# Performance work log

Measured on AMD Instinct MI355X. Metric: run time of the kernel, lower is better.

## Reference

```python
"""Two-layer interleaved hybrid decoder trunk (causal).

Layer i uses token mixer (i mod 2): mixer 0 = LongNet-style dilated sliding-window
attention (three (window, dilation) head groups merged by softmax denominators),
mixer 1 = LFM2-style gated short convolution. Each layer is a single pre-RMSNorm
sub-layer: one combined input projection produces the mixer's columns, the query
columns of a 4-head cross-attention into 256 memory tokens, and a Mamba-style SiLU
gate path; the concatenated [mixer | memory] branch output is gated and sent through
one output projection, then added to the residual stream. A final RMSNorm follows.

Inputs:  x (BATCH, SEQ, D_MODEL) f32, mem (BATCH, 256, D_MODEL) f32,
         positions (BATCH, SEQ) int32, plus per-layer parameters.
Output:  (BATCH, SEQ, D_MODEL).
"""
import jax, jax.numpy as jnp
from jax import lax

D_MODEL = 1024
BATCH = 8
SEQ = 2048
DEPTH = 2

HEAD_DIM = 64
ROT_DIM = HEAD_DIM // 4
ROPE_THETA = 500000.0
DIL_GROUPS = ((128, 1), (512, 4), (2048, 16))
N_GROUPS = len(DIL_GROUPS)
HEADS_PER_GROUP = 8
GROUP_WIDTH = HEADS_PER_GROUP * HEAD_DIM
BLOCK = 128
N_MEM = 256
MEM_HEADS = 4
MEM_WIDTH = MEM_HEADS * HEAD_DIM
CONV_WIDTH = D_MODEL
CONV_K = 3
N_MIXERS = 2
N_ATTN_LAYERS = (DEPTH + 1) // 2
N_CONV_LAYERS = DEPTH // 2
BRANCH_A = GROUP_WIDTH + MEM_WIDTH
BRANCH_B = CONV_WIDTH + MEM_WIDTH
IN_A = 3 * N_GROUPS * GROUP_WIDTH + MEM_WIDTH + BRANCH_A
IN_B = 3 * CONV_WIDTH + MEM_WIDTH + BRANCH_B
EPS = 1e-6


def rms_norm(x, g):
    xf = x.astype(jnp.float32)
    y = xf * lax.rsqrt(jnp.mean(xf * xf, axis=-1, keepdims=True) + EPS)
    return (y * g.astype(jnp.float32)).astype(x.dtype)


def partial_rope(t, positions):
    half = ROT_DIM // 2
    inv_freq = ROPE_THETA ** (-jnp.arange(half, dtype=jnp.float32) * (2.0 / ROT_DIM))
    ang = positions.astype(jnp.float32)[:, :, None] * inv_freq
    cos = jnp.cos(ang)[:, :, None, :]
    sin = jnp.sin(ang)[:, :, None, :]
    tr = t[..., :ROT_DIM].astype(jnp.float32)
    t1, t2 = tr[..., :half], tr[..., half:]
    rot = jnp.concatenate([t1 * cos - t2 * sin, t2 * cos + t1 * sin], axis=-1)
    return jnp.concatenate([rot.astype(t.dtype), t[..., ROT_DIM:]], axis=-1)


def dilated_window_attention(q, k, v, window, dilation):
    """Causal dilated sliding window: query t attends to t, t-d, t-2d, ..., t-window.
    Keys are gathered by stride: positions sharing t mod d form a stream, and inside
    each stream the pattern is a plain causal window of window//d back, computed on
    banded blocks (previous block + current block).
    q, k, v: (B, S, H, Dh). Returns normalised output (B, S, H, Dh) f32 and
    log softmax denominator (B, S, H) f32."""
    b, s, h, dh = q.shape
    n_stream = s // dilation
    span = window // dilation
    nb = -(-n_stream // BLOCK)
    lp = nb * BLOCK

    def to_streams(t):
        t = t.reshape(b, n_stream, dilation, h, dh).transpose(0, 2, 1, 3, 4)
        return jnp.pad(t, ((0, 0), (0, 0), (0, lp - n_stream), (0, 0), (0, 0)))

    def banded(t):
        t = jnp.pad(t, ((0, 0), (0, 0), (BLOCK, 0), (0, 0), (0, 0)))
        t = t.reshape(b, dilation, nb + 1, BLOCK, h, dh)
        return jnp.concatenate([t[:, :, :-1], t[:, :, 1:]], axis=3)

    qb = to_streams(q).reshape(b, dilation, nb, BLOCK, h, dh)
    kb = banded(to_streams(k))
    vb = banded(to_streams(v))

    scores = jnp.einsum('brnqhd,brnkhd->brnhqk', qb, kb).astype(jnp.float32) * (dh ** -0.5)
    qi = jnp.arange(BLOCK)[:, None]
    kj = jnp.arange(2 * BLOCK)[None, :]
    blk = jnp.arange(nb)[:, None, None]
    dist = qi + BLOCK - kj
    kpos = blk * BLOCK + kj - BLOCK
    valid = (dist >= 0) & (dist <= span) & (kpos >= 0)
    scores = jnp.where(valid[None, None, :, None], scores, -jnp.inf)
    lse = jax.nn.logsumexp(scores, axis=-1)
    p = jnp.exp(scores - lse[..., None])
    out = jnp.einsum('brnhqk,brnkhd->brnqhd', p.astype(vb.dtype), vb).astype(jnp.float32)

    out = out.reshape(b, dilation, lp, h, dh)[:, :, :n_stream]
    out = out.transpose(0, 2, 1, 3, 4).reshape(b, s, h, dh)
    lse = lse.transpose(0, 1, 2, 4, 3).reshape(b, dilation, lp, h)[:, :, :n_stream]
    lse = lse.transpose(0, 2, 1, 3).reshape(b, s, h)
    return out, lse


def memory_cross_attention(qm, mem_n, w_mem_kv):
    b, s, _ = qm.shape
    kv = mem_n @ w_mem_kv
    km, vm = jnp.split(kv, 2, axis=-1)
    km = km.reshape(b, N_MEM, MEM_HEADS, HEAD_DIM)
    vm = vm.reshape(b, N_MEM, MEM_HEADS, HEAD_DIM)
    qh = qm.reshape(b, s, MEM_HEADS, HEAD_DIM)
    scores = jnp.einsum('bshd,bmhd->bhsm', qh, km).astype(jnp.float32) * (HEAD_DIM ** -0.5)
    p = jax.nn.softmax(scores, axis=-1)
    out = jnp.einsum('bhsm,bmhd->bshd', p.astype(vm.dtype), vm)
    return out.reshape(b, s, MEM_WIDTH)


def dilated_attention_layer(hn, positions, mem_n, w_in, w_mem_kv, w_out):
    b, s, _ = hn.shape
    gw = N_GROUPS * GROUP_WIDTH
    proj = hn @ w_in
    q, k, v, qm, z = jnp.split(proj, [gw, 2 * gw, 3 * gw, 3 * gw + MEM_WIDTH], axis=-1)
    n_heads = N_GROUPS * HEADS_PER_GROUP
    q = partial_rope(q.reshape(b, s, n_heads, HEAD_DIM), positions)
    k = partial_rope(k.reshape(b, s, n_heads, HEAD_DIM), positions)
    v = v.reshape(b, s, n_heads, HEAD_DIM)
    outs, lses = [], []
    for g, (window, dilation) in enumerate(DIL_GROUPS):
        sl = slice(g * HEADS_PER_GROUP, (g + 1) * HEADS_PER_GROUP)
        o, l = dilated_window_attention(q[:, :, sl], k[:, :, sl], v[:, :, sl], window, dilation)
        outs.append(o)
        lses.append(l)
    wts = jax.nn.softmax(jnp.stack(lses, axis=0), axis=0)
    mix = jnp.sum(wts[..., None] * jnp.stack(outs, axis=0), axis=0)
    mix = mix.reshape(b, s, GROUP_WIDTH).astype(hn.dtype)
    mem_out = memory_cross_attention(qm, mem_n, w_mem_kv)
    y = jnp.concatenate([mix, mem_out], axis=-1) * jax.nn.silu(z)
    return y @ w_out


def short_conv_layer(hn, mem_n, w_in, conv_w, w_mem_kv, w_out):
    c = CONV_WIDTH
    proj = hn @ w_in
    bg, cg, u, qm, z = jnp.split(proj, [c, 2 * c, 3 * c, 3 * c + MEM_WIDTH], axis=-1)
    conv = lax.conv_general_dilated(
        cg * u, conv_w[:, None, :].astype(u.dtype),
        window_strides=(1,), padding=((CONV_K - 1, 0),),
        dimension_numbers=('NWC', 'WIO', 'NWC'), feature_group_count=c)
    mix = bg * conv
    mem_out = memory_cross_attention(qm, mem_n, w_mem_kv)
    y = jnp.concatenate([mix, mem_out], axis=-1) * jax.nn.silu(z)
    return y @ w_out


def setup_inputs(seed: int = 0) -> dict:
    key = jax.random.key(seed)
    ks = jax.random.split(key, 14)
    f32 = jnp.float32

    def nrm(k, shape, fan_in):
        return jax.random.normal(k, shape, f32) * (fan_in ** -0.5)

    x = jax.random.normal(ks[0], (BATCH, SEQ, D_MODEL), f32)
    mem = jax.random.normal(ks[1], (BATCH, N_MEM, D_MODEL), f32)
    offset = jax.random.randint(ks[2], (BATCH, 1), 0, 1024, dtype=jnp.int32)
    positions = offset + jnp.arange(SEQ, dtype=jnp.int32)[None, :]
    norm_g = 1.0 + 0.05 * jax.random.normal(ks[3], (DEPTH, D_MODEL), f32)
    mem_norm_g = 1.0 + 0.05 * jax.random.normal(ks[4], (DEPTH, D_MODEL), f32)
    w_mem_kv = nrm(ks[5], (DEPTH, D_MODEL, 2 * MEM_WIDTH), D_MODEL)
    attn_w_in = nrm(ks[6], (N_ATTN_LAYERS, D_MODEL, IN_A), D_MODEL)
    attn_w_out = nrm(ks[7], (N_ATTN_LAYERS, BRANCH_A, D_MODEL), BRANCH_A)
    conv_w_in = nrm(ks[8], (N_CONV_LAYERS, D_MODEL, IN_B), D_MODEL)
    conv_w = nrm(ks[9], (N_CONV_LAYERS, CONV_K, CONV_WIDTH), CONV_K)
    conv_w_out = nrm(ks[10], (N_CONV_LAYERS, BRANCH_B, D_MODEL), BRANCH_B)
    final_g = 1.0 + 0.05 * jax.random.normal(ks[11], (D_MODEL,), f32)
    return {"x": x, "mem": mem, "positions": positions, "norm_g": norm_g,
            "mem_norm_g": mem_norm_g, "w_mem_kv": w_mem_kv,
            "attn_w_in": attn_w_in, "attn_w_out": attn_w_out,
            "conv_w_in": conv_w_in, "conv_w": conv_w, "conv_w_out": conv_w_out,
            "final_g": final_g}


def reference(x, mem, positions, norm_g, mem_norm_g, w_mem_kv, attn_w_in, attn_w_out,
              conv_w_in, conv_w, conv_w_out, final_g):
    h = x
    for i in range(DEPTH):
        j = i // N_MIXERS
        hn = rms_norm(h, norm_g[i])
        mem_n = rms_norm(mem, mem_norm_g[i])
        if i % N_MIXERS == 0:
            delta = dilated_attention_layer(hn, positions, mem_n, attn_w_in[j],
                                            w_mem_kv[i], attn_w_out[j])
        else:
            delta = short_conv_layer(hn, mem_n, conv_w_in[j], conv_w[j],
                                     w_mem_kv[i], conv_w_out[j])
        h = h + delta
    return rms_norm(h, final_g)
```

## Files before the change

kernel.hip:

```cpp
#include <hip/hip_runtime.h>
#include <hip/hip_cooperative_groups.h>
#include <cstdio>
#include <cstdint>
namespace cg = cooperative_groups;
#ifndef MK_PER_PHASE
#define MK_PER_PHASE 0
#endif
#define PROBE_PH (-1)
#define PROBE_SYNC 0
#define REPS(k) ((k) == PROBE_PH ? 2 : 1)
namespace pg8 {
#define PG8_LAS __attribute__((address_space(3)))
typedef unsigned short bf16_t;
typedef short bf16x8 __attribute__((ext_vector_type(8)));
typedef float f32x4 __attribute__((ext_vector_type(4)));
typedef unsigned u32x4 __attribute__((ext_vector_type(4)));
constexpr int BM = 256, BK = 64, HALF = 128, HTB = HALF * BK * 2  , STAGE_BYTES = 8 * HTB, NXCD = 8, WGM = 8;

__host__ __device__ __forceinline__ int lds_byte(int r, int c) { const int st = (r >> 4) * 2 + (c >> 5), rr = r & 15, cc = c & 31, ob = rr * 64 + cc * 2; return st * 1024 + (ob ^ (((ob >> 9) & 1) << 5)); }
__host__ __device__ __forceinline__ void stage_rc(int b, int& R, int& C) { const int st = b / 1024, sb = b % 1024, swz = sb ^ (((sb >> 9) & 1) << 5); R = (st >> 1) * 16 + swz / 64; C = (st & 1) * 32 + (swz % 64) / 2; }
__host__ __device__ __forceinline__ int perm32(int rho) { const int n = rho >> 4, i = rho & 15; return 8 * (i >> 2) + 4 * n + (i & 3); }

struct Unit { int pm, pn; };
struct Gemm { const bf16_t* A; const bf16_t* Bt; int M, N, K; };
// ... 212 lines not shown
#pragma unroll
                    for (int n = 0; n < 2; ++n) acc[a][b][m][n] = (f32x4){0.f, 0.f, 0.f, 0.f};
        cur = nxt; cA = nA; cB = nB; ++ui;
        if constexpr (ALIGN_EPI) { if (wr == 1) PG8_BAR; }
    }
    PG8_WAIT_V(0);
    if constexpr (!ALIGN_EPI) { if (wr == 0) PG8_BAR; }
    PG8_BAR;
    if constexpr (Epi::AFTER_DRAIN) { E.fused(acc, cur, wr, wc, fr, fq, lds, wid, lane); S.done(cur); }
#undef PG8_SA
#undef PG8_SB
#undef PG8_STAGE
#undef PG8_LDA
#undef PG8_LDB
#undef PG8_MMA
#undef PG8_WAIT_V
#undef PG8_WAIT_L
#undef PG8_BAR
#undef PG8_SCHED
}
}
constexpr int NB = 8, SEQ = 2048, DM = 1024, MT = NB * SEQ;
constexpr int INA = 5632, INB = 4608, BRA = 768, BRB = 1280, NMEM = 256, MEMROWS = NB * NMEM, KVW = 512;
constexpr float RMS_EPS = 1e-6f;
constexpr size_t MiB = 1u << 20;
constexpr size_t WS_WINA = 1 * MiB, WS_WINB = 12 * MiB, WS_WOA = 21 * MiB, WS_WOB = 23 * MiB, WS_WKV = 26 * MiB;
constexpr size_t WS_KV = 28 * MiB;
constexpr size_t WS_LSE = 32 * MiB;
constexpr size_t WS_ROPE = 34 * MiB;
constexpr size_t WS_SSQ = 35 * MiB;
constexpr size_t WS_HN = 36 * MiB;
constexpr size_t WS_MEMN = 68 * MiB;
constexpr size_t WS_PROJ = 76 * MiB;
constexpr size_t WS_H1B = 220 * MiB;
constexpr size_t WS_END = 252 * MiB;
static_assert(WS_PROJ + (size_t)MT * INA * 2 <= WS_END && WS_PROJ + (size_t)MT * INB * 2 <= WS_H1B && WS_HN + (size_t)MT * BRB * 2 <= WS_PROJ, "d_ws map");

#define LAS __attribute__((address_space(3)))
typedef unsigned short bf16;
typedef unsigned u32x4 __attribute__((ext_vector_type(4)));
typedef unsigned u32x2 __attribute__((ext_vector_type(2)));
typedef float f32x4 __attribute__((ext_vector_type(4)));
typedef short bf16x8 __attribute__((ext_vector_type(8)));
constexpr int NTHR = 512, NWAVES = 8;
constexpr int LDS_BYTES = 147456;
constexpr int MISC_OFF = 131072 + 320;
constexpr size_t WS_CTL = 0, CTL_ZERO_BYTES = 65536;
constexpr int CW_BAR = 1024;

__device__ __forceinline__ unsigned f2bf(float f) { unsigned u = __builtin_bit_cast(unsigned, f); return (u + 0x7fffu + ((u >> 16) & 1u)) >> 16; }
__device__ __forceinline__ unsigned pk2(float lo, float hi) { return f2bf(lo) | (f2bf(hi) << 16); }
__device__ __forceinline__ float bflo(unsigned w) { return __builtin_bit_cast(float, w << 16); }
__device__ __forceinline__ float bfhi(unsigned w) { return __builtin_bit_cast(float, w & 0xffff0000u); }
__device__ __forceinline__ float wave_sum(float v) {
#pragma unroll
    for (int o = 1; o < 64; o <<= 1) v += __shfl_xor(v, o);
    return v;
}
__device__ __forceinline__ float silu(float z) { return z / (1.0f + __expf(-z)); }

__device__ __forceinline__ void p0_transpose_item(const float* W, int K, int N, bf16* WT, const float* g, LAS float* scr, int item, int lane) {
    const int nblk = N / 32, kb = item / nblk, nb = item % nblk, k0 = 64 * kb, n0 = 32 * nb;
#pragma unroll 8
    for (int i = 0; i < 32; ++i) { const int kk = 2 * i + (lane >> 5); float v = W[(size_t)(k0 + kk) * N + n0 + (lane & 31)]; if (g) v *= g[k0 + kk]; scr[kk * 33 + (lane & 31)] = v; }
    asm volatile("s_waitcnt lgkmcnt(0)" ::: "memory");
    const int c = lane & 7;
#pragma unroll
    for (int j = 0; j < 4; ++j) { const int n = (lane >> 3) + 8 * j; const LAS float* s = scr + (8 * c) * 33 + n;
        u32x4 o; o.x = pk2(s[0 * 33], s[1 * 33]); o.y = pk2(s[2 * 33], s[3 * 33]); o.z = pk2(s[4 * 33], s[5 * 33]); o.w = pk2(s[6 * 33], s[7 * 33]);
        *(u32x4*)(WT + (size_t)(n0 + n) * K + k0 + 8 * c) = o; }
    asm volatile("s_waitcnt lgkmcnt(0)" ::: "memory");
}
__device__ __forceinline__ void rms_row_to_bf16(const float* xrow, const float* g, bf16* orow, int lane) {
    const f32x4* xr = (const f32x4*)xrow + lane; const f32x4* gr = (const f32x4*)g + lane;
    f32x4 v[4]; float s = 0.f;
#pragma unroll
    for (int j = 0; j < 4; ++j) { v[j] = xr[64 * j]; s += (v[j].x * v[j].x + v[j].y * v[j].y) + (v[j].z * v[j].z + v[j].w * v[j].w); }
    const float r = 1.0f / sqrtf(wave_sum(s) * (1.f / DM) + RMS_EPS);
    unsigned long long* o8 = (unsigned long long*)orow + lane;
#pragma unroll
    for (int j = 0; j < 4; ++j) { const f32x4 gg = gr[64 * j]; o8[64 * j] = (unsigned long long)pk2(v[j].x * r * gg.x, v[j].y * r * gg.y) | ((unsigned long long)pk2(v[j].z * r * gg.z, v[j].w * r * gg.w) << 32); }
}

constexpr int KROWB = 144, VROWB = 544, LDS_KOFF = 0, LDS_VOFF = 256 * KROWB, ATT_LDS = LDS_VOFF + 64 * VROWB;
template <bool WIN>
__device__ __forceinline__ void attn_core(const LAS unsigned char* Kl, const LAS unsigned char* Vl, int q0, bf16x8 qf0, bf16x8 qf1, bool firstblk, int wave, int fr, int fq, f32x4 (&o)[4], float& lse2) {
    constexpr int NT = WIN ? 9 : 16, NK = WIN ? 5 : 8;
    const int kb0 = WIN ? q0 : 0;
    f32x4 s[NT];
#pragma unroll
    for (int t = 0; t < NT; ++t) {
        const LAS unsigned char* kp = Kl + (kb0 + 16 * t + fr) * KROWB + fq * 16;
        const bf16x8 a0 = *(const LAS bf16x8*)kp, a1 = *(const LAS bf16x8*)(kp + 64);
        f32x4 z = (f32x4){0.f, 0.f, 0.f, 0.f};
        z = __builtin_amdgcn_mfma_f32_16x16x32_bf16(a0, qf0, z, 0, 0, 0);
        s[t] = __builtin_amdgcn_mfma_f32_16x16x32_bf16(a1, qf1, z, 0, 0, 0);
    }
    if (WIN) {
        const int dd = fr - 4 * fq; const float NEG = -INFINITY;
#pragma unroll
        for (int i = 0; i < 4; ++i) { if (dd - i > 0) s[0][i] = NEG; if (dd - i < 0) s[NT - 1][i] = NEG; }
        if (firstblk) {
#pragma unroll
            for (int t = 0; t < NT - 1; ++t) if (wave + t < 8) s[t] = (f32x4){NEG, NEG, NEG, NEG};
        }
    }
    float m = s[0][0];
#pragma unroll
    for (int t = 0; t < NT; ++t) m = fmaxf(fmaxf(m, fmaxf(s[t][0], s[t][1])), fmaxf(s[t][2], s[t][3]));
    m = fmaxf(m, __shfl_xor(m, 16)); m = fmaxf(m, __shfl_xor(m, 32));
    float sum = 0.f;
#pragma unroll
    for (int t = 0; t < NT; ++t) {
#pragma unroll
        for (int i = 0; i < 4; ++i) { s[t][i] = __builtin_amdgcn_exp2f(s[t][i] - m); sum += s[t][i]; } }
    sum += __shfl_xor(sum, 16); sum += __shfl_xor(sum, 32);
    lse2 = m + __builtin_log2f(sum);
    bf16x8 pf[NK];
#pragma unroll
    for (int k = 0; k < NK; ++k) { u32x4 w; w.x = pg8::cvt_pk_bf16(s[2 * k][0], s[2 * k][1]); w.y = pg8::cvt_pk_bf16(s[2 * k][2], s[2 * k][3]);
        if (2 * k + 1 < NT) { w.z = pg8::cvt_pk_bf16(s[2 * k + 1][0], s[2 * k + 1][1]); w.w = pg8::cvt_pk_bf16(s[2 * k + 1][2], s[2 * k + 1][3]); } else { w.z = 0u; w.w = 0u; }
        pf[k] = __builtin_bit_cast(bf16x8, w); }
    const float inv = 1.0f / sum;
#pragma unroll
    for (int dt = 0; dt < 4; ++dt) {
        f32x4 acc = (f32x4){0.f, 0.f, 0.f, 0.f};
#pragma unroll
        for (int k = 0; k < NK; ++k) {
            const LAS unsigned char* vp = Vl + (16 * dt + fr) * VROWB + (kb0 + 32 * k + 4 * fq) * 2;
            const u32x2 lo = *(const LAS u32x2*)vp, hi = *(const LAS u32x2*)(vp + 32);
            const bf16x8 vf = __builtin_bit_cast(bf16x8, (u32x4){lo.x, lo.y, hi.x, hi.y});
            acc = __builtin_amdgcn_mfma_f32_16x16x32_bf16(vf, pf[k], acc, 0, 0, 0);
        }
        o[dt] = acc * inv;
    }
}
template <class RowOff>
__device__ __forceinline__ void attn_stage(LAS unsigned char* Kl, LAS unsigned char* Vl, const bf16* Kg, const bf16* Vg, const RowOff& rowoff, int tid) {
    u32x4 kv[4], vv[4];
#pragma unroll
    for (int i = 0; i < 4; ++i) { const int c = tid + NTHR * i, row = c >> 3, ch = c & 7; const size_t off = rowoff(row) + ch * 8;
        kv[i] = *(const u32x4*)(Kg + off); vv[i] = *(const u32x4*)(Vg + off); }
#pragma unroll
    for (int i = 0; i < 4; ++i) { const int c = tid + NTHR * i, row = c >> 3, ch = c & 7;
        *(LAS u32x4*)(Kl + row * KROWB + ch * 16) = kv[i];
#pragma unroll
        for (int j = 0; j < 8; ++j) { const unsigned w = vv[i][j >> 1]; *(LAS unsigned short*)(Vl + (ch * 8 + j) * VROWB + row * 2) = (unsigned short)((j & 1) ? (w >> 16) : (w & 0xffffu)); } }
}

#define RLX_AGENT __ATOMIC_RELAXED, __HIP_MEMORY_SCOPE_AGENT
#define XB_TMO      128
#define XB_XCNT(j)  (256  + 64 * (j))
#define XB_XSUB(j)  (1280 + 64 * (j))
#define XB_XGEN(j)  (2304 + 64 * (j))
#define XB_TOP      3328
#define XB_TOPGEN   3392
#define XCD_BAR_WORDS 3456
#define XB_SPIN_CAP (1u << 18)

__device__ __forceinline__ unsigned xb_ld(unsigned* p)              { return __hip_atomic_load(p, __ATOMIC_RELAXED, __HIP_MEMORY_SCOPE_AGENT); }
__device__ __forceinline__ unsigned xb_add(unsigned* p, unsigned v) { return __hip_atomic_fetch_add(p, v, __ATOMIC_RELAXED, __HIP_MEMORY_SCOPE_AGENT); }
__device__ __forceinline__ unsigned xb_xcc_id() { return (unsigned)__builtin_amdgcn_s_getreg((3 << 11) | 20) & 0xFu; }
#define XB_SPIN(cond, bar) do { unsigned _sp = 0; while (cond) { __builtin_amdgcn_s_sleep(1); \
    if ((++_sp & 255u) == 0u) { if (xb_ld(&(bar)[XB_TMO])) break; if (_sp > XB_SPIN_CAP) { atomicAdd(&(bar)[XB_TMO], 1u); break; } } } } while (0)

struct XcdBarrier {
    unsigned* bar; unsigned x;
    volatile LAS unsigned* st;
};

__device__ __forceinline__ XcdBarrier xcd_barrier_post(unsigned* bar, volatile LAS unsigned* st) {
    XcdBarrier b; b.bar = bar; b.x = xb_xcc_id(); b.st = st;
    if (threadIdx.x == 0) (void)xb_add(&bar[XB_XCNT(b.x)], 1u);
    return b;
}
__device__ __forceinline__ void xcd_barrier_complete(unsigned* bar, unsigned x, unsigned& nloc, unsigned& nx) {
    const unsigned G = gridDim.x * gridDim.y * gridDim.z;
    unsigned sum, cnt, mine, sp = 0u;
    for (;;) {
        sum = 0u; cnt = 0u; mine = 0u;
#pragma unroll
        for (unsigned j = 0; j < 16; ++j) { const unsigned c = xb_ld(&bar[XB_XCNT(j)]); sum += c; cnt += (c > 0u) ? 1u : 0u; mine = (j == x) ? c : mine; }
        if (sum == G) break;
        __builtin_amdgcn_s_sleep(1);
        if ((++sp & 255u) == 0u) { if (xb_ld(&bar[XB_TMO])) break; if (sp > XB_SPIN_CAP) { atomicAdd(&bar[XB_TMO], 1u); break; } }
    }
    nloc = mine > 0u ? mine : 1u; nx = cnt > 0u ? cnt : 1u;
}

__device__ __forceinline__ void xcd_barrier(const XcdBarrier& b) {
    asm volatile("s_waitcnt vmcnt(0)" ::: "memory");
    __syncthreads();
    if (threadIdx.x == 0) {
        unsigned* bar = b.bar;
        __builtin_amdgcn_s_waitcnt(0);
        unsigned nloc = b.st[0], nx = b.st[1];
        if (nloc == 0u) { xcd_barrier_complete(bar, b.x, nloc, nx); b.st[0] = nloc; b.st[1] = nx; }
        const unsigned old = xb_add(&bar[XB_XSUB(b.x)], 1u);
        const unsigned gen = old / nloc;
        if (old + 1u == (gen + 1u) * nloc) {
            __builtin_amdgcn_fence(__ATOMIC_RELEASE, "agent");
            asm volatile("s_waitcnt vmcnt(0)" ::: "memory");
            const unsigned og = xb_add(&bar[XB_TOP], 1u);
            const unsigned tg = og / nx;
            if (og + 1u == (tg + 1u) * nx) xb_add(&bar[XB_TOPGEN], 1u);
            else XB_SPIN(xb_ld(&bar[XB_TOPGEN]) == tg, bar);
            __builtin_amdgcn_fence(__ATOMIC_ACQUIRE, "agent");
            xb_add(&bar[XB_XGEN(b.x)], 1u);
            asm volatile("s_waitcnt vmcnt(0)" ::: "memory");
        } else {
            XB_SPIN(xb_ld(&bar[XB_XGEN(b.x)]) == gen, bar);
            __builtin_amdgcn_fence(__ATOMIC_ACQUIRE, "agent");
            asm volatile("s_waitcnt vmcnt(0)" ::: "memory");
        }
    }
    __syncthreads();
}

struct Args { const float* x; const float* mem; const int* pos; const float* norm_g; const float* mem_norm_g; const float* w_mem_kv; const float* attn_w_in; const float* attn_w_out;
              const float* conv_w_in; const float* conv_w; const float* conv_w_out; const float* final_g; float* out; unsigned char* ws; int ph_lo, ph_hi; };

__device__ __forceinline__ void mem_attn_unit(int u, const bf16* proj, int ldp, int qcol, int zcol, const bf16* kvb, bf16* y, int ldy, int ycol, LAS unsigned char* lds, int tid, int wave, int fr, int fq) {
    const int b = u >> 6, h = (u >> 4) & 3, qb = u & 15;
    LAS unsigned char* Kl = lds + LDS_KOFF; LAS unsigned char* Vl = lds + LDS_VOFF;
    const bf16* Kg = kvb + (size_t)b * NMEM * KVW + h * 64;
    attn_stage(Kl, Vl, Kg, Kg + 256, [](int row) { return (size_t)row * KVW; }, tid);
    const size_t row = (size_t)b * SEQ + qb * 128 + wave * 16 + fr;
    const bf16* qp = proj + row * ldp + qcol + h * 64 + 8 * fq;
    const bf16x8 qf0 = *(const bf16x8*)qp, qf1 = *(const bf16x8*)(qp + 32);
    u32x2 zr[4];
#pragma unroll
    for (int dt = 0; dt < 4; ++dt) zr[dt] = *(const u32x2*)(proj + row * ldp + zcol + h * 64 + 16 * dt + 4 * fq);
    __syncthreads();
    f32x4 o[4]; float lse2;
    attn_core<false>(Kl, Vl, 0, qf0, qf1, false, wave, fr, fq, o, lse2);
#pragma unroll
    for (int dt = 0; dt < 4; ++dt) { u32x2 w; w.x = pk2(o[dt][0] * silu(bflo(zr[dt].x)), o[dt][1] * silu(bfhi(zr[dt].x))); w.y = pk2(o[dt][2] * silu(bflo(zr[dt].y)), o[dt][3] * silu(bfhi(zr[dt].y)));
        *(u32x2*)(y + row * ldy + ycol + h * 64 + 16 * dt + 4 * fq) = w; }
    __syncthreads();
}
__device__ __forceinline__ void dil_attn_unit(int u, bf16* proj, float* lse, LAS unsigned char* lds, int tid, int wave, int fr, int fq, bool dry, bf16* dryout) {
    const int b = u / 384, rem = u % 384, hh = rem >> 4, idx = rem & 15, g = hh >> 3;
    const int dil = g == 0 ? 1 : (g == 1 ? 4 : 16), lgblk = g == 0 ? 4 : (g == 1 ? 2 : 0);
    const int r = idx >> lgblk, j = idx & ((1 << lgblk) - 1);
    LAS unsigned char* Kl = lds + LDS_KOFF; LAS unsigned char* Vl = lds + LDS_VOFF;
    const size_t base = (size_t)b * SEQ;
    attn_stage(Kl, Vl, proj + 1536 + hh * 64, proj + 3072 + hh * 64,
               [=](int row) { int p = 128 * (j - 1) + row; p = p < 0 ? 0 : p; return (base + (size_t)(p * dil + r)) * INA; }, tid);
    if (tid < 128) *(LAS u32x4*)(Vl + (tid >> 1) * VROWB + 512 + (tid & 1) * 16) = (u32x4){0u, 0u, 0u, 0u};
    const int q0 = wave * 16;
    const size_t row = base + (size_t)((128 * j + q0 + fr) * dil + r);
    bf16* qp = proj + row * INA + hh * 64;
    const bf16x8 qf0 = *(const bf16x8*)(qp + 8 * fq), qf1 = *(const bf16x8*)(qp + 32 + 8 * fq);
    __syncthreads();
    f32x4 o[4]; float lse2;
    attn_core<true>(Kl, Vl, q0, qf0, qf1, j == 0, wave, fr, fq, o, lse2);
    bf16* op = dry ? dryout + (((row * 24 + hh) & 0x7fff) * 64) : qp;
#pragma unroll
    for (int dt = 0; dt < 4; ++dt) { u32x2 w; w.x = pk2(o[dt][0], o[dt][1]); w.y = pk2(o[dt][2], o[dt][3]); *(u32x2*)(op + 16 * dt + 4 * fq) = w; }
    if (fq == 0 && !dry) lse[((size_t)g * MT + row) * 8 + (hh & 7)] = lse2;
    __syncthreads();
}

__global__ void __launch_bounds__(NTHR, 2) fwd_megakernel(Args a) {
    extern __shared__ __attribute__((aligned(16))) unsigned char lds_raw[];
    LAS unsigned char* lds = (LAS unsigned char*)lds_raw;
    cg::grid_group grid = cg::this_grid();
    const int tid = threadIdx.x, lane = tid & 63, wave = __builtin_amdgcn_readfirstlane(tid >> 6), fr = lane & 15, fq = lane >> 4;
    const int G = gridDim.x, cb = blockIdx.x;
    const int gw = cb * NWAVES + wave, NGW = G * NWAVES;
    const size_t gt = (size_t)cb * NTHR + tid, NGT = (size_t)G * NTHR;
    unsigned char* ws = a.ws;
    bf16* WinA = (bf16*)(ws + WS_WINA); bf16* WinB = (bf16*)(ws + WS_WINB); bf16* WoA = (bf16*)(ws + WS_WOA); bf16* WoB = (bf16*)(ws + WS_WOB); bf16* Wkv = (bf16*)(ws + WS_WKV);
    bf16* KV = (bf16*)(ws + WS_KV); float* LSE = (float*)(ws + WS_LSE); float* ROPE = (float*)(ws + WS_ROPE); float* SSQ = (float*)(ws + WS_SSQ);
    bf16* HN = (bf16*)(ws + WS_HN); bf16* Y = HN; bf16* MEMN = (bf16*)(ws + WS_MEMN); bf16* PROJ = (bf16*)(ws + WS_PROJ); bf16* H1B = (bf16*)(ws + WS_H1B);
    const int lo = a.ph_lo, hi = a.ph_hi;
    if (hi < 0) grid.sync();
    volatile LAS unsigned* MISC = (volatile LAS unsigned*)(lds + MISC_OFF);
    if (tid < 32) MISC[tid] = 0u;
    __syncthreads();
    XcdBarrier bar = xcd_barrier_post((unsigned*)(ws + WS_CTL) + CW_BAR, MISC + 8);
#define IN(k) (lo <= (k) && (k) < hi)
#define SEAM(k) do { if (IN(k) && IN((k) + 1)) { xcd_barrier(bar); if (PROBE_SYNC) xcd_barrier(bar); } } while (0)

    if (IN(0)) for (int rep = 0; rep < REPS(0); ++rep) { const bool dry = (PROBE_PH == 0) && rep == 0; (void)dry;
        LAS float* scr = (LAS float*)(lds + wave * 16384);
        constexpr int I_A = 16 * (INA / 32), I_B = 16 * (INB / 32), I_OA = (BRA / 64) * 32, I_OB = (BRB / 64) * 32, I_KV = 16 * (KVW / 32);
        constexpr int NITEMS = I_A + I_B + I_OA + I_OB + 2 * I_KV;
        for (int it = gw; it < NITEMS; it += NGW) {
            int r = it;
            if (r < I_A) { p0_transpose_item(a.attn_w_in, DM, INA, WinA, nullptr, scr, r, lane); continue; } r -= I_A;
            if (r < I_B) { p0_transpose_item(a.conv_w_in, DM, INB, WinB, a.norm_g + DM, scr, r, lane); continue; } r -= I_B;
            if (r < I_OA) { p0_transpose_item(a.attn_w_out, BRA, DM, WoA, nullptr, scr, r, lane); continue; } r -= I_OA;
            if (r < I_OB) { p0_transpose_item(a.conv_w_out, BRB, DM, WoB, nullptr, scr, r, lane); continue; } r -= I_OB;
            if (r < I_KV) { p0_transpose_item(a.w_mem_kv, DM, KVW, Wkv, nullptr, scr, r, lane); continue; } r -= I_KV;
            p0_transpose_item(a.w_mem_kv + (size_t)DM * KVW, DM, KVW, Wkv + (size_t)KVW * DM, nullptr, scr, r, lane);
        }
        for (int m = gw; m < MT; m += NGW) rms_row_to_bf16(a.x + (size_t)m * DM, a.norm_g, HN + (size_t)m * DM, lane);
        for (int m = gw; m < 2 * MEMROWS; m += NGW) { const int L = m / MEMROWS, mr = m % MEMROWS; rms_row_to_bf16(a.mem + (size_t)mr * DM, a.mem_norm_g + L * DM, MEMN + (size_t)m * DM, lane); }
        for (size_t i = gt; i < (size_t)MT * 8; i += NGT) { const int row = (int)(i >> 3), j = (int)(i & 7);
            const float inv = (float)pow(500000.0, -(double)j * 0.125); const float ang = (float)a.pos[row] * inv;
            ROPE[(size_t)row * 16 + j] = (float)cos((double)ang); ROPE[(size_t)row * 16 + 8 + j] = (float)sin((double)ang); }
    }
    SEAM(0);
    if (IN(1)) for (int rep = 0; rep < REPS(1); ++rep) { const bool dry = (PROBE_PH == 1) && rep == 0; (void)dry;
        { pg8::Gemm g{HN, WinA, MT, INA, DM}; pg8::StaticOrder S; S.init(MT, INA, G, cb); pg8::EpiProj0 E{PROJ, INA, ROPE};
          pg8::gemm_phase<pg8::EpiProj0, pg8::StaticOrder, true, true>(lds, g, S, E); }
        const int c1 = cb - G / 2;
        if (c1 >= 0 && c1 < 16) { pg8::Gemm g{MEMN, Wkv, MEMROWS, KVW, DM}; pg8::StaticOrder S; S.init(MEMROWS, KVW, G, c1); pg8::EpiPlain E{KV, KVW};
          pg8::gemm_phase<pg8::EpiPlain, pg8::StaticOrder, true, true>(lds, g, S, E); }
        if (c1 >= 16 && c1 < 32) { pg8::Gemm g{MEMN + (size_t)MEMROWS * DM, Wkv + (size_t)KVW * DM, MEMROWS, KVW, DM}; pg8::StaticOrder S; S.init(MEMROWS, KVW, G, c1 - 16); pg8::EpiPlain E{KV + (size_t)MEMROWS * KVW, KVW};
          pg8::gemm_phase<pg8::EpiPlain, pg8::StaticOrder, true, true>(lds, g, S, E); }
    }
    SEAM(1);
    if (IN(2)) for (int rep = 0; rep < REPS(2); ++rep) { const bool dry = (PROBE_PH == 2) && rep == 0; (void)dry;
        for (int u = cb; u < 512; u += G) mem_attn_unit(u, PROJ, INA, 4608, 4864 + 512, KV, Y, BRA, 512, lds, tid, wave, fr, fq);
        for (int u = cb; u < 3072; u += G) dil_attn_unit(u, PROJ, LSE, lds, tid, wave, fr, fq, dry, (bf16*)(ws + WS_END));
    }
    SEAM(2);
    if (IN(3)) for (int rep = 0; rep < REPS(3); ++rep) { const bool dry = (PROBE_PH == 3) && rep == 0; (void)dry;
        for (size_t it = gt; it < (size_t)MT * 64; it += NGT) { const size_t row = it >> 6; const int c = (int)(it & 63), h = c >> 3;
            const float l0 = LSE[row * 8 + h], l1 = LSE[((size_t)MT + row) * 8 + h], l2 = LSE[((size_t)2 * MT + row) * 8 + h];
            const float mx = fmaxf(l0, fmaxf(l1, l2)); float w0 = __builtin_amdgcn_exp2f(l0 - mx), w1 = __builtin_amdgcn_exp2f(l1 - mx), w2 = __builtin_amdgcn_exp2f(l2 - mx);
            const float inv = 1.0f / (w0 + w1 + w2); w0 *= inv; w1 *= inv; w2 *= inv;
            const bf16* pr = PROJ + row * INA + c * 8;
            const u32x4 o0 = *(const u32x4*)pr, o1 = *(const u32x4*)(pr + 512), o2 = *(const u32x4*)(pr + 1024), z = *(const u32x4*)(pr + 4864);
            u32x4 y;
#pragma unroll
            for (int k = 0; k < 4; ++k) { const float mlo = w0 * bflo(o0[k]) + w1 * bflo(o1[k]) + w2 * bflo(o2[k]), mhi = w0 * bfhi(o0[k]) + w1 * bfhi(o1[k]) + w2 * bfhi(o2[k]);
                y[k] = pk2(mlo * silu(bflo(z[k])), mhi * silu(bfhi(z[k]))); }
            *(u32x4*)(Y + row * BRA + c * 8) = y; }
    }
    SEAM(3);
    if (IN(4)) for (int rep = 0; rep < REPS(4); ++rep) { const bool dry = (PROBE_PH == 4) && rep == 0; (void)dry;
        pg8::Gemm g{Y, WoA, MT, DM, BRA}; pg8::StaticOrder S; S.init(MT, DM, G, cb); pg8::EpiH1 E{a.x, a.out, H1B, SSQ};
        pg8::gemm_phase<pg8::EpiH1, pg8::StaticOrder, true, true>(lds, g, S, E);
    }
    SEAM(4);
    if (IN(5)) for (int rep = 0; rep < REPS(5); ++rep) { const bool dry = (PROBE_PH == 5) && rep == 0; (void)dry;
        pg8::Gemm g{H1B, WinB, MT, INB, DM}; pg8::StaticOrder S; S.init(MT, INB, G, cb); pg8::EpiProj1 E{PROJ, INB, SSQ};
        pg8::gemm_phase<pg8::EpiProj1, pg8::StaticOrder, true, true>(lds, g, S, E);
    }
    SEAM(5);
    if (IN(6)) for (int rep = 0; rep < REPS(6); ++rep) { const bool dry = (PROBE_PH == 6) && rep == 0; (void)dry;
        for (int u = cb; u < 512; u += G) mem_attn_unit(u, PROJ, INB, 3072, 3328 + 1024, KV + (size_t)MEMROWS * KVW, Y, BRB, 1024, lds, tid, wave, fr, fq);
        for (size_t it = gt; it < (size_t)(MT / 16) * 128; it += NGT) { const size_t t0 = (it >> 7) * 16; const int c = (int)(it & 127);
            const f32x4* cw = (const f32x4*)(a.conv_w + c * 8);
            const f32x4 w0a = cw[0], w0b = cw[1], w1a = cw[256], w1b = cw[257], w2a = cw[512], w2b = cw[513];
            float w0[8] = {w0a[0], w0a[1], w0a[2], w0a[3], w0b[0], w0b[1], w0b[2], w0b[3]}, w1[8] = {w1a[0], w1a[1], w1a[2], w1a[3], w1b[0], w1b[1], w1b[2], w1b[3]},
                  w2[8] = {w2a[0], w2a[1], w2a[2], w2a[3], w2b[0], w2b[1], w2b[2], w2b[3]};
            float am2[8], am1[8];
            if ((t0 & (SEQ - 1)) == 0) {
#pragma unroll
                for (int k = 0; k < 8; ++k) { am2[k] = 0.f; am1[k] = 0.f; }
            } else { const bf16* p2 = PROJ + (t0 - 2) * INB + c * 8; const bf16* p1 = PROJ + (t0 - 1) * INB + c * 8;
                const u32x4 c2 = *(const u32x4*)(p2 + 1024), u2 = *(const u32x4*)(p2 + 2048), c1 = *(const u32x4*)(p1 + 1024), u1 = *(const u32x4*)(p1 + 2048);
#pragma unroll
                for (int k = 0; k < 4; ++k) { am2[2 * k] = bflo(c2[k]) * bflo(u2[k]); am2[2 * k + 1] = bfhi(c2[k]) * bfhi(u2[k]); am1[2 * k] = bflo(c1[k]) * bflo(u1[k]); am1[2 * k + 1] = bfhi(c1[k]) * bfhi(u1[k]); } }
#pragma unroll 4
            for (int tt = 0; tt < 16; ++tt) { const bf16* p = PROJ + (t0 + tt) * INB + c * 8;
                const u32x4 bg = *(const u32x4*)p, cg_ = *(const u32x4*)(p + 1024), uu = *(const u32x4*)(p + 2048), zz = *(const u32x4*)(p + 3328);
                float a0[8], yv[8];
#pragma unroll
                for (int k = 0; k < 4; ++k) { a0[2 * k] = bflo(cg_[k]) * bflo(uu[k]); a0[2 * k + 1] = bfhi(cg_[k]) * bfhi(uu[k]); }
#pragma unroll
                for (int k = 0; k < 8; ++k) { const float cv = w0[k] * am2[k] + w1[k] * am1[k] + w2[k] * a0[k]; const unsigned bw = bg[k >> 1], zw = zz[k >> 1];
                    const float bgv = (k & 1) ? bfhi(bw) : bflo(bw), zv = (k & 1) ? bfhi(zw) : bflo(zw); yv[k] = bgv * cv * silu(zv); am2[k] = am1[k]; am1[k] = a0[k]; }
                u32x4 y; y.x = pk2(yv[0], yv[1]); y.y = pk2(yv[2], yv[3]); y.z = pk2(yv[4], yv[5]); y.w = pk2(yv[6], yv[7]);
                *(u32x4*)(Y + (t0 + tt) * BRB + c * 8) = y; } }
    }
    SEAM(6);
    if (IN(7)) for (int rep = 0; rep < REPS(7); ++rep) { const bool dry = (PROBE_PH == 7) && rep == 0; (void)dry;
        pg8::Gemm g{Y, WoB, MT, DM, BRB}; pg8::StaticOrder S; S.init(MT, DM, G, cb); pg8::EpiH2 E{a.out, dry ? (float*)PROJ : a.out};
        pg8::gemm_phase<pg8::EpiH2, pg8::StaticOrder, true, true>(lds, g, S, E);
    }
    SEAM(7);
    if (IN(8)) for (int rep = 0; rep < REPS(8); ++rep) { const bool dry = (PROBE_PH == 8) && rep == 0; (void)dry;
        for (int m = gw; m < MT; m += NGW) { f32x4* xr = (f32x4*)(a.out + (size_t)m * DM) + lane; const f32x4* gr = (const f32x4*)a.final_g + lane; f32x4* xo = dry ? (f32x4*)((float*)PROJ + (size_t)m * DM) + lane : xr;
            f32x4 v[4]; float s = 0.f;
#pragma unroll
            for (int j = 0; j < 4; ++j) { v[j] = xr[64 * j]; s += (v[j].x * v[j].x + v[j].y * v[j].y) + (v[j].z * v[j].z + v[j].w * v[j].w); }
            const float r = 1.0f / sqrtf(wave_sum(s) * (1.f / DM) + RMS_EPS);
#pragma unroll
            for (int j = 0; j < 4; ++j) xo[64 * j] = v[j] * r * gr[64 * j]; }
    }
#undef IN
#undef SEAM
}

constexpr int N_PHASES = 9;
extern "C" void kernel_launch(void* const* d_in, const int* in_sizes, int n_in, void* d_out, int out_size, void* d_ws, size_t ws_size, hipStream_t stream) {
    static int grid = 0;
    if (grid == 0) {
        int dev = 0, cus = 0, per_cu = 0;
        hipGetDevice(&dev); hipDeviceGetAttribute(&cus, hipDeviceAttributeMultiprocessorCount, dev);
        if (hipFuncSetAttribute((const void*)fwd_megakernel, hipFuncAttributeMaxDynamicSharedMemorySize, LDS_BYTES) != hipSuccess) fprintf(stderr, "kernel_launch: hipFuncSetAttribute failed\n");
        if (hipOccupancyMaxActiveBlocksPerMultiprocessor(&per_cu, (const void*)fwd_megakernel, NTHR, LDS_BYTES) != hipSuccess || per_cu < 1) { fprintf(stderr, "kernel_launch: occupancy query gave %d\n", per_cu); per_cu = 1; }
        (void)hipGetLastError();
        grid = cus * 1;
        if (ws_size < WS_END) { fprintf(stderr, "kernel_launch: workspace too small (%zu)\n", ws_size); grid = -1; }
    }
    if (grid < 0) return;
    if (hipMemsetAsync((char*)d_ws + WS_CTL, 0, CTL_ZERO_BYTES, stream) != hipSuccess) { fprintf(stderr, "kernel_launch: memset failed\n"); return; }
    Args a{};
    a.x = (const float*)d_in[0]; a.mem = (const float*)d_in[1]; a.pos = (const int*)d_in[2]; a.norm_g = (const float*)d_in[3]; a.mem_norm_g = (const float*)d_in[4];
    a.w_mem_kv = (const float*)d_in[5]; a.attn_w_in = (const float*)d_in[6]; a.attn_w_out = (const float*)d_in[7]; a.conv_w_in = (const float*)d_in[8];
    a.conv_w = (const float*)d_in[9]; a.conv_w_out = (const float*)d_in[10]; a.final_g = (const float*)d_in[11]; a.out = (float*)d_out; a.ws = (unsigned char*)d_ws;
#if MK_PER_PHASE
    for (int p = 0; p < N_PHASES; ++p) { a.ph_lo = p; a.ph_hi = p + 1; hipLaunchKernelGGL(fwd_megakernel, dim3(grid), dim3(NTHR), LDS_BYTES, stream, a); }
#else
    a.ph_lo = 0; a.ph_hi = N_PHASES;
    void* args[] = {&a};
    hipError_t e = hipLaunchCooperativeKernel((const void*)fwd_megakernel, dim3(grid), dim3(NTHR), args, LDS_BYTES, stream);
    if (e != hipSuccess) fprintf(stderr, "kernel_launch: cooperative launch failed: %s (grid %d)\n", hipGetErrorString(e), grid);
#endif
}
```

Measured before the change: 730.6 us.

## Prefetch next attention unit into registers and store V row-major with transpose reads

Memory and dilated attention units are merged into one persistent loop. While the current unit computes, each block loads the next unit's K/V/Q/Z into registers, and writes them to LDS after a barrier, so global loads overlap with compute. V is now stored row-major and read with ds_read_tr16_b64 transpose loads, replacing the scattered 2-byte LDS transpose stores. Fully masked key tiles on the first window block skip their QK and PV MFMAs. The cost is higher register pressure from the prefetch buffers and an extra barrier per unit.

Result: faster. 692.2 us (-5.3%).

```diff
diff --git a/kernel.hip b/kernel.hip
--- a/kernel.hip
+++ b/kernel.hip
@@ -318,7 +318,8 @@
     for (int j = 0; j < 4; ++j) { const f32x4 gg = gr[64 * j]; o8[64 * j] = (unsigned long long)pk2(v[j].x * r * gg.x, v[j].y * r * gg.y) | ((unsigned long long)pk2(v[j].z * r * gg.z, v[j].w * r * gg.w) << 32); }
 }
 
-constexpr int KROWB = 144, VROWB = 544, LDS_KOFF = 0, LDS_VOFF = 256 * KROWB, ATT_LDS = LDS_VOFF + 64 * VROWB;
+constexpr int KROWB = 144, VROWB = 160, LDS_KOFF = 0, LDS_VOFF = 256 * KROWB, ATT_LDS = LDS_VOFF + 272 * VROWB;
+typedef short v4i16_t __attribute__((ext_vector_type(4)));
 template <bool WIN>
 __device__ __forceinline__ void attn_core(const LAS unsigned char* Kl, const LAS unsigned char* Vl, int q0, bf16x8 qf0, bf16x8 qf1, bool firstblk, int wave, int fr, int fq, f32x4 (&o)[4], float& lse2) {
     constexpr int NT = WIN ? 9 : 16, NK = WIN ? 5 : 8;
@@ -326,6 +327,7 @@
     f32x4 s[NT];
 #pragma unroll
     for (int t = 0; t < NT; ++t) {
+        if (WIN && firstblk && wave + t < 8) { s[t] = (f32x4){-INFINITY, -INFINITY, -INFINITY, -INFINITY}; continue; }
         const LAS unsigned char* kp = Kl + (kb0 + 16 * t + fr) * KROWB + fq * 16;
         const bf16x8 a0 = *(const LAS bf16x8*)kp, a1 = *(const LAS bf16x8*)(kp + 64);
         f32x4 z = (f32x4){0.f, 0.f, 0.f, 0.f};
@@ -336,10 +338,6 @@
         const int dd = fr - 4 * fq; const float NEG = -INFINITY;
 #pragma unroll
         for (int i = 0; i < 4; ++i) { if (dd - i > 0) s[0][i] = NEG; if (dd - i < 0) s[NT - 1][i] = NEG; }
-        if (firstblk) {
-#pragma unroll
-            for (int t = 0; t < NT - 1; ++t) if (wave + t < 8) s[t] = (f32x4){NEG, NEG, NEG, NEG};
-        }
     }
     float m = s[0][0];
 #pragma unroll
@@ -363,27 +361,15 @@
         f32x4 acc = (f32x4){0.f, 0.f, 0.f, 0.f};
 #pragma unroll
         for (int k = 0; k < NK; ++k) {
-            const LAS unsigned char* vp = Vl + (16 * dt + fr) * VROWB + (kb0 + 32 * k + 4 * fq) * 2;
-            const u32x2 lo = *(const LAS u32x2*)vp, hi = *(const LAS u32x2*)(vp + 32);
-            const bf16x8 vf = __builtin_bit_cast(bf16x8, (u32x4){lo.x, lo.y, hi.x, hi.y});
+            if (WIN && firstblk && wave + 2 * k + 1 < 8) continue;
+            const LAS unsigned char* vp = Vl + (kb0 + 32 * k + 4 * fq + (fr >> 2)) * VROWB + (16 * dt + 4 * (fr & 3)) * 2;
+            const v4i16_t lo = __builtin_amdgcn_ds_read_tr16_b64_v4i16((LAS v4i16_t*)vp), hi = __builtin_amdgcn_ds_read_tr16_b64_v4i16((LAS v4i16_t*)(vp + 16 * VROWB));
+            const bf16x8 vf = (bf16x8){lo[0], lo[1], lo[2], lo[3], hi[0], hi[1], hi[2], hi[3]};
             acc = __builtin_amdgcn_mfma_f32_16x16x32_bf16(vf, pf[k], acc, 0, 0, 0);
         }
         o[dt] = acc * inv;
     }
 }
-template <class RowOff>
-__device__ __forceinline__ void attn_stage(LAS unsigned char* Kl, LAS unsigned char* Vl, const bf16* Kg, const bf16* Vg, const RowOff& rowoff, int tid) {
-    u32x4 kv[4], vv[4];
-#pragma unroll
-    for (int i = 0; i < 4; ++i) { const int c = tid + NTHR * i, row = c >> 3, ch = c & 7; const size_t off = rowoff(row) + ch * 8;
-        kv[i] = *(const u32x4*)(Kg + off); vv[i] = *(const u32x4*)(Vg + off); }
-#pragma unroll
-    for (int i = 0; i < 4; ++i) { const int c = tid + NTHR * i, row = c >> 3, ch = c & 7;
-        *(LAS u32x4*)(Kl + row * KROWB + ch * 16) = kv[i];
-#pragma unroll
-        for (int j = 0; j < 8; ++j) { const unsigned w = vv[i][j >> 1]; *(LAS unsigned short*)(Vl + (ch * 8 + j) * VROWB + row * 2) = (unsigned short)((j & 1) ? (w >> 16) : (w & 0xffffu)); } }
-}
-
 #define RLX_AGENT __ATOMIC_RELAXED, __HIP_MEMORY_SCOPE_AGENT
 #define XB_TMO      128
 #define XB_XCNT(j)  (256  + 64 * (j))
@@ -456,45 +442,82 @@
 struct Args { const float* x; const float* mem; const int* pos; const float* norm_g; const float* mem_norm_g; const float* w_mem_kv; const float* attn_w_in; const float* attn_w_out;
               const float* conv_w_in; const float* conv_w; const float* conv_w_out; const float* final_g; float* out; unsigned char* ws; int ph_lo, ph_hi; };
 
-__device__ __forceinline__ void mem_attn_unit(int u, const bf16* proj, int ldp, int qcol, int zcol, const bf16* kvb, bf16* y, int ldy, int ycol, LAS unsigned char* lds, int tid, int wave, int fr, int fq) {
-    const int b = u >> 6, h = (u >> 4) & 3, qb = u & 15;
+
+struct AttnJob { bf16* proj; int ldp, qcol, zcol; const bf16* kvb; bf16* y; int ldy, ycol, n_mem, n_dil; float* lse; };
+struct UnitRegs { u32x4 kv[4], vv[4]; bf16x8 qf0, qf1; u32x2 zr[4]; };
+__device__ __forceinline__ void dil_decode(int u, int& b, int& hh, int& g, int& dil, int& r, int& j) {
+    b = u / 384; const int rem = u % 384; hh = rem >> 4; const int idx = rem & 15; g = hh >> 3;
+    dil = g == 0 ? 1 : (g == 1 ? 4 : 16); const int lgblk = g == 0 ? 4 : (g == 1 ? 2 : 0);
+    r = idx >> lgblk; j = idx & ((1 << lgblk) - 1);
+}
+__device__ __forceinline__ void unit_load(const AttnJob& J, int u, UnitRegs& R, int tid, int wave, int fr, int fq) {
+    if (u < J.n_mem) {
+        const int b = u >> 6, h = (u >> 4) & 3, qb = u & 15;
+        const bf16* Kg = J.kvb + (size_t)b * NMEM * KVW + h * 64;
+#pragma unroll
+        for (int i = 0; i < 4; ++i) { const int c = tid + NTHR * i, row = c >> 3, ch = c & 7; const size_t off = (size_t)row * KVW + ch * 8;
+            R.kv[i] = *(const u32x4*)(Kg + off); R.vv[i] = *(const u32x4*)(Kg + off + 256); }
+        const size_t row = (size_t)b * SEQ + qb * 128 + wave * 16 + fr;
+        const bf16* qp = J.proj + row * J.ldp + J.qcol + h * 64 + 8 * fq;
+        R.qf0 = *(const bf16x8*)qp; R.qf1 = *(const bf16x8*)(qp + 32);
+#pragma unroll
+        for (int dt = 0; dt < 4; ++dt) R.zr[dt] = *(const u32x2*)(J.proj + row * J.ldp + J.zcol + h * 64 + 16 * dt + 4 * fq);
+    } else {
+        int b, hh, g, dil, r, j; dil_decode(u - J.n_mem, b, hh, g, dil, r, j);
+        const size_t base = (size_t)b * SEQ; const bf16* Kg = J.proj + 1536 + hh * 64;
+#pragma unroll
+        for (int i = 0; i < 4; ++i) { const int c = tid + NTHR * i, row = c >> 3, ch = c & 7; int p = 128 * (j - 1) + row; p = p < 0 ? 0 : p;
+            const size_t off = (base + (size_t)(p * dil + r)) * INA + ch * 8;
+            R.kv[i] = *(const u32x4*)(Kg + off); R.vv[i] = *(const u32x4*)(Kg + off + 1536); }
+        const size_t row = base + (size_t)((128 * j + wave * 16 + fr) * dil + r);
+        const bf16* qp = J.proj + row * INA + hh * 64 + 8 * fq;
+        R.qf0 = *(const bf16x8*)qp; R.qf1 = *(const bf16x8*)(qp + 32);
+#pragma unroll
+        for (int dt = 0; dt < 4; ++dt) R.zr[dt] = (u32x2){0u, 0u};
+    }
+}
+__device__ __forceinline__ void unit_store(const UnitRegs& R, LAS unsigned char* Kl, LAS unsigned char* Vl, int tid) {
+#pragma unroll
+    for (int i = 0; i < 4; ++i) { const int c = tid + NTHR * i, row = c >> 3, ch = c & 7;
+        *(LAS u32x4*)(Kl + row * KROWB + ch * 16) = R.kv[i]; *(LAS u32x4*)(Vl + row * VROWB + ch * 16) = R.vv[i]; }
+}
+__device__ __forceinline__ void unit_compute(const AttnJob& J, int u, bf16x8 qf0, bf16x8 qf1, const u32x2 (&zr)[4], const LAS unsigned char* Kl, const LAS unsigned char* Vl, int wave, int fr, int fq) {
+    f32x4 o[4]; float lse2;
+    if (u < J.n_mem) {
+        const int b = u >> 6, h = (u >> 4) & 3, qb = u & 15;
+        const size_t row = (size_t)b * SEQ + qb * 128 + wave * 16 + fr;
+        attn_core<false>(Kl, Vl, 0, qf0, qf1, false, wave, fr, fq, o, lse2);
+#pragma unroll
+        for (int dt = 0; dt < 4; ++dt) { u32x2 w; w.x = pk2(o[dt][0] * silu(bflo(zr[dt].x)), o[dt][1] * silu(bfhi(zr[dt].x))); w.y = pk2(o[dt][2] * silu(bflo(zr[dt].y)), o[dt][3] * silu(bfhi(zr[dt].y)));
+            *(u32x2*)(J.y + row * J.ldy + J.ycol + h * 64 + 16 * dt + 4 * fq) = w; }
+    } else {
+        int b, hh, g, dil, r, j; dil_decode(u - J.n_mem, b, hh, g, dil, r, j);
+        const size_t row = (size_t)b * SEQ + (size_t)((128 * j + wave * 16 + fr) * dil + r);
+        attn_core<true>(Kl, Vl, wave * 16, qf0, qf1, j == 0, wave, fr, fq, o, lse2);
+        bf16* op = J.proj + row * INA + hh * 64;
+#pragma unroll
+        for (int dt = 0; dt < 4; ++dt) { u32x2 w; w.x = pk2(o[dt][0], o[dt][1]); w.y = pk2(o[dt][2], o[dt][3]); *(u32x2*)(op + 16 * dt + 4 * fq) = w; }
+        if (fq == 0) J.lse[((size_t)g * MT + row) * 8 + (hh & 7)] = lse2;
+    }
+}
+__device__ __forceinline__ void attn_phase(const AttnJob& J, LAS unsigned char* lds, int cb, int G, int tid, int wave, int fr, int fq) {
+    const int ntot = J.n_mem + J.n_dil; int u = cb;
     LAS unsigned char* Kl = lds + LDS_KOFF; LAS unsigned char* Vl = lds + LDS_VOFF;
-    const bf16* Kg = kvb + (size_t)b * NMEM * KVW + h * 64;
-    attn_stage(Kl, Vl, Kg, Kg + 256, [](int row) { return (size_t)row * KVW; }, tid);
-    const size_t row = (size_t)b * SEQ + qb * 128 + wave * 16 + fr;
-    const bf16* qp = proj + row * ldp + qcol + h * 64 + 8 * fq;
-    const bf16x8 qf0 = *(const bf16x8*)qp, qf1 = *(const bf16x8*)(qp + 32);
-    u32x2 zr[4];
-#pragma unroll
-    for (int dt = 0; dt < 4; ++dt) zr[dt] = *(const u32x2*)(proj + row * ldp + zcol + h * 64 + 16 * dt + 4 * fq);
-    __syncthreads();
-    f32x4 o[4]; float lse2;
-    attn_core<false>(Kl, Vl, 0, qf0, qf1, false, wave, fr, fq, o, lse2);
-#pragma unroll
-    for (int dt = 0; dt < 4; ++dt) { u32x2 w; w.x = pk2(o[dt][0] * silu(bflo(zr[dt].x)), o[dt][1] * silu(bfhi(zr[dt].x))); w.y = pk2(o[dt][2] * silu(bflo(zr[dt].y)), o[dt][3] * silu(bfhi(zr[dt].y)));
-        *(u32x2*)(y + row * ldy + ycol + h * 64 + 16 * dt + 4 * fq) = w; }
-    __syncthreads();
-}
-__device__ __forceinline__ void dil_attn_unit(int u, bf16* proj, float* lse, LAS unsigned char* lds, int tid, int wave, int fr, int fq, bool dry, bf16* dryout) {
-    const int b = u / 384, rem = u % 384, hh = rem >> 4, idx = rem & 15, g = hh >> 3;
-    const int dil = g == 0 ? 1 : (g == 1 ? 4 : 16), lgblk = g == 0 ? 4 : (g == 1 ? 2 : 0);
-    const int r = idx >> lgblk, j = idx & ((1 << lgblk) - 1);
-    LAS unsigned char* Kl = lds + LDS_KOFF; LAS unsigned char* Vl = lds + LDS_VOFF;
-    const size_t base = (size_t)b * SEQ;
-    attn_stage(Kl, Vl, proj + 1536 + hh * 64, proj + 3072 + hh * 64,
-               [=](int row) { int p = 128 * (j - 1) + row; p = p < 0 ? 0 : p; return (base + (size_t)(p * dil + r)) * INA; }, tid);
-    if (tid < 128) *(LAS u32x4*)(Vl + (tid >> 1) * VROWB + 512 + (tid & 1) * 16) = (u32x4){0u, 0u, 0u, 0u};
-    const int q0 = wave * 16;
-    const size_t row = base + (size_t)((128 * j + q0 + fr) * dil + r);
-    bf16* qp = proj + row * INA + hh * 64;
-    const bf16x8 qf0 = *(const bf16x8*)(qp + 8 * fq), qf1 = *(const bf16x8*)(qp + 32 + 8 * fq);
-    __syncthreads();
-    f32x4 o[4]; float lse2;
-    attn_core<true>(Kl, Vl, q0, qf0, qf1, j == 0, wave, fr, fq, o, lse2);
-    bf16* op = dry ? dryout + (((row * 24 + hh) & 0x7fff) * 64) : qp;
-#pragma unroll
-    for (int dt = 0; dt < 4; ++dt) { u32x2 w; w.x = pk2(o[dt][0], o[dt][1]); w.y = pk2(o[dt][2], o[dt][3]); *(u32x2*)(op + 16 * dt + 4 * fq) = w; }
-    if (fq == 0 && !dry) lse[((size_t)g * MT + row) * 8 + (hh & 7)] = lse2;
+    if (u < ntot) {
+        if (tid < 160) *(LAS u32x4*)(Vl + 256 * VROWB + tid * 16) = (u32x4){0u, 0u, 0u, 0u};
+        UnitRegs R; unit_load(J, u, R, tid, wave, fr, fq); unit_store(R, Kl, Vl, tid);
+        bf16x8 q0 = R.qf0, q1 = R.qf1; u32x2 z[4] = {R.zr[0], R.zr[1], R.zr[2], R.zr[3]};
+        __syncthreads();
+        for (;;) {
+            const int un = u + G; const bool more = un < ntot;
+            if (more) unit_load(J, un, R, tid, wave, fr, fq);
+            unit_compute(J, u, q0, q1, z, Kl, Vl, wave, fr, fq);
+            if (!more) break;
+            __syncthreads();
+            unit_store(R, Kl, Vl, tid); q0 = R.qf0; q1 = R.qf1; z[0] = R.zr[0]; z[1] = R.zr[1]; z[2] = R.zr[2]; z[3] = R.zr[3]; u = un;
+            __syncthreads();
+        }
+    }
     __syncthreads();
 }
 
@@ -550,8 +573,8 @@
     }
     SEAM(1);
     if (IN(2)) for (int rep = 0; rep < REPS(2); ++rep) { const bool dry = (PROBE_PH == 2) && rep == 0; (void)dry;
-        for (int u = cb; u < 512; u += G) mem_attn_unit(u, PROJ, INA, 4608, 4864 + 512, KV, Y, BRA, 512, lds, tid, wave, fr, fq);
-        for (int u = cb; u < 3072; u += G) dil_attn_unit(u, PROJ, LSE, lds, tid, wave, fr, fq, dry, (bf16*)(ws + WS_END));
+        const AttnJob J{PROJ, INA, 4608, 4864 + 512, KV, Y, BRA, 512, 512, 3072, LSE};
+        attn_phase(J, lds, cb, G, tid, wave, fr, fq);
     }
     SEAM(2);
     if (IN(3)) for (int rep = 0; rep < REPS(3); ++rep) { const bool dry = (PROBE_PH == 3) && rep == 0; (void)dry;
@@ -579,7 +602,8 @@
     }
     SEAM(5);
     if (IN(6)) for (int rep = 0; rep < REPS(6); ++rep) { const bool dry = (PROBE_PH == 6) && rep == 0; (void)dry;
-        for (int u = cb; u < 512; u += G) mem_attn_unit(u, PROJ, INB, 3072, 3328 + 1024, KV + (size_t)MEMROWS * KVW, Y, BRB, 1024, lds, tid, wave, fr, fq);
+        { const AttnJob J{PROJ, INB, 3072, 3328 + 1024, KV + (size_t)MEMROWS * KVW, Y, BRB, 1024, 512, 0, LSE};
+          attn_phase(J, lds, cb, G, tid, wave, fr, fq); }
         for (size_t it = gt; it < (size_t)(MT / 16) * 128; it += NGT) { const size_t t0 = (it >> 7) * 16; const int c = (int)(it & 127);
             const f32x4* cw = (const f32x4*)(a.conv_w + c * 8);
             const f32x4 w0a = cw[0], w0b = cw[1], w1a = cw[256], w1b = cw[257], w2a = cw[512], w2b = cw[513];
```
